# Kernel optimization log

Measured on AMD Instinct MI355X. Metric: run time of the kernel, lower is better.

The kernel has to match this reference:

```python
"""Two-layer bidirectional hybrid encoder trunk.

Layer 0: pre-RMSNorm -> 2-D neighbourhood attention (NATTEN style, learned 2-D relative
         position bias) -> residual; pre-RMSNorm -> squared-ReLU MLP -> residual.
Layer 1: pre-RMSNorm -> LongNet-style dilated sliding-window attention (3 head groups,
         partial rotary, groups merged by softmax-denominator weights) -> residual;
         pre-RMSNorm -> squared-ReLU MLP -> residual.
Final RMSNorm.

Input  x: (BATCH, SEQ, D_MODEL) float32
Output  : (BATCH, SEQ, D_MODEL)
"""
import jax, jax.numpy as jnp
from jax import lax
import numpy as np

D_MODEL = 2048
BATCH = 2
SEQ = 16384
DEPTH = 2

GRID_W = 64
HEAD_DIM = 128
NA_HEADS = D_MODEL // HEAD_DIM
NA_WIN_ROWS = 8
NA_WIN_COLS = 16
DIL_GROUPS = ((128, 1), (512, 4), (2048, 16))
DIL_HEADS = 8
ROPE_THETA = 500000.0
ROPE_DIM = HEAD_DIM // 4
D_FF = 4 * D_MODEL
N_MIXERS = 2
BLOCK_Q = 128
EPS = 1e-6
NEG = -1e30


def rms_norm(x, g):
    xf = x.astype(jnp.float32)
    y = xf * lax.rsqrt(jnp.mean(xf * xf, axis=-1, keepdims=True) + EPS)
    return (y * g.astype(jnp.float32)).astype(x.dtype)


def sq_relu_mlp(h, w1, w2):
    return jnp.square(jax.nn.relu(h @ w1)) @ w2


def neighbourhood_attention(h, w_qkv, rpb, w_o):
    """2-D neighbourhood attention over the (ROWS, GRID_W) token grid.
    h: (B, T, D); w_qkv: (D, 3*NA_HEADS*HEAD_DIM); rpb: (NA_HEADS, 2*NA_WIN_ROWS-1, 2*NA_WIN_COLS-1)."""
    B, T, _ = h.shape
    rows = T // GRID_W
    kh = min(NA_WIN_ROWS, rows)
    kw = NA_WIN_COLS
    qkv = (h @ w_qkv).reshape(B, rows, GRID_W, 3, NA_HEADS, HEAD_DIM)
    q = qkv[:, :, :, 0] * (HEAD_DIM ** -0.5)
    k = qkv[:, :, :, 1]
    v = qkv[:, :, :, 2]
    cols = np.arange(GRID_W)
    col_start = np.clip(cols - kw // 2, 0, GRID_W - kw)
    col_mask = (cols[None, :] >= col_start[:, None]) & (cols[None, :] < col_start[:, None] + kw)
    col_idx = np.clip(cols[None, :] - cols[:, None] + NA_WIN_COLS - 1, 0, 2 * NA_WIN_COLS - 2)
    rpb_cols = rpb[:, :, col_idx].transpose(0, 2, 1, 3)
    mask = jnp.asarray(col_mask)[:, None, :]

    def one_row(r):
        rs = jnp.clip(r - kh // 2, 0, rows - kh)
        q_r = lax.dynamic_index_in_dim(q, r, axis=1, keepdims=False)
        k_r = lax.dynamic_slice_in_dim(k, rs, kh, axis=1)
        v_r = lax.dynamic_slice_in_dim(v, rs, kh, axis=1)
        row_off = rs + jnp.arange(kh) - r
        bias = jnp.take(rpb_cols, row_off + NA_WIN_ROWS - 1, axis=2)
        s = jnp.einsum('bqhd,brwhd->bhqrw', q_r, k_r).astype(jnp.float32)
        s = s + bias.astype(jnp.float32)[None]
        s = jnp.where(mask, s, NEG)
        p = jax.nn.softmax(s, axis=(-2, -1))
        return jnp.einsum('bhqrw,brwhd->bqhd', p.astype(v.dtype), v_r)

    out = lax.map(one_row, jnp.arange(rows))
    out = out.transpose(1, 0, 2, 3, 4).reshape(B, T, NA_HEADS * HEAD_DIM)
    return out @ w_o


def apply_partial_rotary(x, cos, sin):
    """x: (B, T, H, hd); rotary (half-split) on the first ROPE_DIM dims."""
    half = ROPE_DIM // 2
    x1 = x[..., :half]
    x2 = x[..., half:ROPE_DIM]
    return jnp.concatenate([x1 * cos - x2 * sin, x2 * cos + x1 * sin, x[..., ROPE_DIM:]], axis=-1)


def banded_attention(q, k, v, half):
    """Bidirectional sliding-window attention along axis -2 with |i-j| <= half.
    q (pre-scaled), k, v: (..., L, hd). Returns o (..., L, hd) and log-sum-exp (..., L)."""
    L, hd = q.shape[-2], q.shape[-1]
    lead = q.shape[:-2]
    nl = len(lead)
    qb = min(BLOCK_Q, L)
    nb = -(-L // qb)
    pad = nb * qb - L
    qp = jnp.pad(q, [(0, 0)] * nl + [(0, pad), (0, 0)]).reshape(*lead, nb, qb, hd)
    kp = jnp.pad(k, [(0, 0)] * nl + [(half, half + pad), (0, 0)])
    vp = jnp.pad(v, [(0, 0)] * nl + [(half, half + pad), (0, 0)])
    idx = np.arange(nb)[:, None] * qb + np.arange(qb + 2 * half)[None, :]
    kb = jnp.take(kp, idx, axis=-2)
    vb = jnp.take(vp, idx, axis=-2)
    qpos = np.arange(nb)[:, None] * qb + np.arange(qb)[None, :]
    kpos = idx - half
    valid = ((np.abs(kpos[:, None, :] - qpos[:, :, None]) <= half)
             & (kpos[:, None, :] >= 0) & (kpos[:, None, :] < L))
    s = jnp.einsum('...nqd,...nkd->...nqk', qp, kb).astype(jnp.float32)
    s = jnp.where(jnp.asarray(valid), s, NEG)
    lse = jax.nn.logsumexp(s, axis=-1)
    p = jnp.exp(s - lse[..., None])
    o = jnp.einsum('...nqk,...nkd->...nqd', p.astype(v.dtype), vb)
    o = o.reshape(*lead, nb * qb, hd)[..., :L, :]
    lse = lse.reshape(*lead, nb * qb)[..., :L]
    return o, lse


def dilated_attention(h, w_qkv, w_o):
    """LongNet-style mixture of dilated bidirectional windows.
    h: (B, T, D); w_qkv: (D, G*3*DIL_HEADS*HEAD_DIM); w_o: (DIL_HEADS*HEAD_DIM, D)."""
    B, T, _ = h.shape
    G = len(DIL_GROUPS)
    qkv = (h @ w_qkv).reshape(B, T, G, 3, DIL_HEADS, HEAD_DIM)
    pos = jnp.arange(T, dtype=jnp.float32)
    inv_freq = ROPE_THETA ** (-jnp.arange(0, ROPE_DIM, 2, dtype=jnp.float32) / ROPE_DIM)
    ang = pos[:, None] * inv_freq[None, :]
    cos = jnp.cos(ang)[:, None, :].astype(h.dtype)
    sin = jnp.sin(ang)[:, None, :].astype(h.dtype)
    outs, lses = [], []
    for g, (window, dil) in enumerate(DIL_GROUPS):
        L = T // dil
        n_side = (window // 2) // dil

        def split(t):
            return t.reshape(B, L, dil, DIL_HEADS, HEAD_DIM).transpose(0, 3, 2, 1, 4)

        q = apply_partial_rotary(qkv[:, :, g, 0], cos, sin) * (HEAD_DIM ** -0.5)
        k = apply_partial_rotary(qkv[:, :, g, 1], cos, sin)
        v = qkv[:, :, g, 2]
        o, lse = banded_attention(split(q), split(k), split(v), n_side)
        outs.append(o.transpose(0, 3, 2, 1, 4).reshape(B, T, DIL_HEADS, HEAD_DIM))
        lses.append(lse.transpose(0, 3, 2, 1).reshape(B, T, DIL_HEADS))
    wts = jax.nn.softmax(jnp.stack(lses, axis=0), axis=0)
    o = jnp.einsum('gbth,gbthd->bthd', wts.astype(h.dtype), jnp.stack(outs, axis=0))
    return o.reshape(B, T, DIL_HEADS * HEAD_DIM) @ w_o


def setup_inputs(seed: int = 0) -> dict:
    key = jax.random.key(seed)
    ks = jax.random.split(key, 16)
    f32 = jnp.float32
    G = len(DIL_GROUPS)

    def w(k, shape, fan_in):
        return jax.random.normal(k, shape, f32) * (fan_in ** -0.5)

    def gain(k):
        return 1.0 + 0.02 * jax.random.normal(k, (D_MODEL,), f32)

    return {
        "x": jax.random.normal(ks[0], (BATCH, SEQ, D_MODEL), f32),
        "na_norm": gain(ks[1]),
        "na_wqkv": w(ks[2], (D_MODEL, 3 * NA_HEADS * HEAD_DIM), D_MODEL),
        "na_rpb": 0.1 * jax.random.normal(ks[3], (NA_HEADS, 2 * NA_WIN_ROWS - 1, 2 * NA_WIN_COLS - 1), f32),
        "na_wo": w(ks[4], (NA_HEADS * HEAD_DIM, D_MODEL), NA_HEADS * HEAD_DIM),
        "ffn0_norm": gain(ks[5]),
        "ffn0_w1": w(ks[6], (D_MODEL, D_FF), D_MODEL),
        "ffn0_w2": w(ks[7], (D_FF, D_MODEL), D_FF),
        "dil_norm": gain(ks[8]),
        "dil_wqkv": w(ks[9], (D_MODEL, G * 3 * DIL_HEADS * HEAD_DIM), D_MODEL),
        "dil_wo": w(ks[10], (DIL_HEADS * HEAD_DIM, D_MODEL), DIL_HEADS * HEAD_DIM),
        "ffn1_norm": gain(ks[11]),
        "ffn1_w1": w(ks[12], (D_MODEL, D_FF), D_MODEL),
        "ffn1_w2": w(ks[13], (D_FF, D_MODEL), D_FF),
        "final_norm": gain(ks[14]),
    }


def reference(x, na_norm, na_wqkv, na_rpb, na_wo, ffn0_norm, ffn0_w1, ffn0_w2,
              dil_norm, dil_wqkv, dil_wo, ffn1_norm, ffn1_w1, ffn1_w2, final_norm):
    mixer_norms = (na_norm, dil_norm)
    ffns = ((ffn0_norm, ffn0_w1, ffn0_w2), (ffn1_norm, ffn1_w1, ffn1_w2))
    for i in range(DEPTH):
        m = i % N_MIXERS
        hn = rms_norm(x, mixer_norms[m])
        if m == 0:
            x = x + neighbourhood_attention(hn, na_wqkv, na_rpb, na_wo)
        else:
            x = x + dilated_attention(hn, dil_wqkv, dil_wo)
        g, w1, w2 = ffns[i]
        x = x + sq_relu_mlp(rms_norm(x, g), w1, w2)
    return rms_norm(x, final_norm)
```

## Files before the change

kernel.hip:

```cpp
#include <hip/hip_runtime.h>
#include <hip/hip_cooperative_groups.h>
#include <cstdio>
#include <cstdint>
#include <cmath>
namespace cg = cooperative_groups;
namespace pg8 {
#define PG8_LAS __attribute__((address_space(3)))
typedef unsigned short bf16_t;
typedef short bf16x8 __attribute__((ext_vector_type(8)));
typedef float f32x4 __attribute__((ext_vector_type(4)));
typedef unsigned u32x4 __attribute__((ext_vector_type(4)));
constexpr int BM = 256, BK = 64, HALF = 128, HTB = HALF * BK * 2  , STAGE_BYTES = 8 * HTB, NXCD = 8, WGM = 8;

__host__ __device__ __forceinline__ int lds_byte(int r, int c) { const int st = (r >> 4) * 2 + (c >> 5), rr = r & 15, cc = c & 31, ob = rr * 64 + cc * 2; return st * 1024 + (ob ^ (((ob >> 9) & 1) << 5)); }
__host__ __device__ __forceinline__ void stage_rc(int b, int& R, int& C) { const int st = b / 1024, sb = b % 1024, swz = sb ^ (((sb >> 9) & 1) << 5); R = (st >> 1) * 16 + swz / 64; C = (st & 1) * 32 + (swz % 64) / 2; }
__host__ __device__ __forceinline__ int perm32(int rho) { const int n = rho >> 4, i = rho & 15; return 8 * (i >> 2) + 4 * n + (i & 3); }

struct Unit { int pm, pn; };
struct Gemm { const bf16_t* A; const bf16_t* Bt; int M, N, K, lda; };

struct StaticOrder {
    int nM, nN, nwg, G, c, wgm;
    __host__ __device__ void init(int M, int N, int G_, int c_) { nM = M / BM; nN = N / BM; nwg = nM * nN; G = G_; c = c_; wgm = WGM; }
    __host__ __device__ bool next(int i, Unit& u) const {
// ... 247 lines not shown
__device__ __forceinline__ void softmax_pv(f32x16& st, const unsigned (&trB)[2], St& S) {
    float mx = st[0];
#pragma unroll
    for (int i = 1; i < 16; ++i) mx = fmaxf(mx, st[i]);
    mx = fmaxf(mx, __shfl_xor(mx, 32));
    const float mn = fmaxf(S.m, mx), alpha = __builtin_amdgcn_exp2f(S.m - mn);
    float rs = 0.f;
#pragma unroll
    for (int i = 0; i < 16; ++i) { st[i] = __builtin_amdgcn_exp2f(st[i] - mn); rs += st[i]; }
    rs += __shfl_xor(rs, 32);
    S.l = S.l * alpha + rs;
    if (__builtin_amdgcn_ballot_w64(mn > S.m) != 0ull) {
#pragma unroll
        for (int db = 0; db < 4; ++db)
#pragma unroll
            for (int i = 0; i < 16; ++i) S.O[db][i] *= alpha;
    }
    S.m = mn;
    asm volatile("" ::: "memory");
    unsigned tb0 = trB[0], tb1 = trB[1]; asm volatile("" : "+v"(tb0), "+v"(tb1));
#pragma unroll
    for (int s = 0; s < 2; ++s) {
        u32x4 pw; pw.x = cvtpk(st[8 * s + 0], st[8 * s + 1]); pw.y = cvtpk(st[8 * s + 2], st[8 * s + 3]); pw.z = cvtpk(st[8 * s + 4], st[8 * s + 5]); pw.w = cvtpk(st[8 * s + 6], st[8 * s + 7]);
        const bf16x8 pf = __builtin_bit_cast(bf16x8, pw);
#pragma unroll
        for (int db = 0; db < 4; ++db) {
            const s16x4 a0 = vtr((ALDS const unsigned char*)((tb0 ^ (unsigned)(db << 6)) + 4096u * s)), a1 = vtr((ALDS const unsigned char*)((tb1 ^ (unsigned)(db << 6)) + 4096u * s));
            const bf16x8 vf = {a0[0], a0[1], a0[2], a0[3], a1[0], a1[1], a1[2], a1[3]};
            S.O[db] = __builtin_amdgcn_mfma_f32_32x32x16_bf16(vf, pf, S.O[db], 0, 0, 0);
        }
    }
    asm volatile("" ::: "memory");
}
__device__ __forceinline__ void softmax_pv2(f32x16& s0, f32x16& s1, const unsigned (&trA)[2], const unsigned (&trB)[2], St& S) {
    float mx = fmaxf(s0[0], s1[0]);
#pragma unroll
    for (int i = 1; i < 16; ++i) mx = fmaxf(mx, fmaxf(s0[i], s1[i]));
    mx = fmaxf(mx, __shfl_xor(mx, 32));
    const float mn = fmaxf(S.m, mx), alpha = __builtin_amdgcn_exp2f(S.m - mn);
    float rs = 0.f;
#pragma unroll
    for (int i = 0; i < 16; ++i) { s0[i] = __builtin_amdgcn_exp2f(s0[i] - mn); s1[i] = __builtin_amdgcn_exp2f(s1[i] - mn); rs += s0[i] + s1[i]; }
    rs += __shfl_xor(rs, 32);
    S.l = S.l * alpha + rs;
    if (__builtin_amdgcn_ballot_w64(mn > S.m) != 0ull) {
#pragma unroll
        for (int db = 0; db < 4; ++db)
#pragma unroll
            for (int i = 0; i < 16; ++i) S.O[db][i] *= alpha;
    }
    S.m = mn;
    asm volatile("" ::: "memory");
    unsigned a0 = trA[0], a1 = trA[1], b0 = trB[0], b1 = trB[1]; asm volatile("" : "+v"(a0), "+v"(a1), "+v"(b0), "+v"(b1));
#pragma unroll
    for (int tl = 0; tl < 2; ++tl)
#pragma unroll
    for (int s = 0; s < 2; ++s) {
        const f32x16& st = tl ? s1 : s0; const unsigned t0 = tl ? b0 : a0, t1 = tl ? b1 : a1;
        u32x4 pw; pw.x = cvtpk(st[8 * s + 0], st[8 * s + 1]); pw.y = cvtpk(st[8 * s + 2], st[8 * s + 3]); pw.z = cvtpk(st[8 * s + 4], st[8 * s + 5]); pw.w = cvtpk(st[8 * s + 6], st[8 * s + 7]);
        const bf16x8 pf = __builtin_bit_cast(bf16x8, pw);
#pragma unroll
        for (int db = 0; db < 4; ++db) {
            const s16x4 v0 = vtr((ALDS const unsigned char*)((t0 ^ (unsigned)(db << 6)) + 4096u * s)), v1 = vtr((ALDS const unsigned char*)((t1 ^ (unsigned)(db << 6)) + 4096u * s));
            const bf16x8 vf = {v0[0], v0[1], v0[2], v0[3], v1[0], v1[1], v1[2], v1[3]};
            S.O[db] = __builtin_amdgcn_mfma_f32_32x32x16_bf16(vf, pf, S.O[db], 0, 0, 0);
        }
    }
    asm volatile("" ::: "memory");
}
#define ATT_BASES(ldsbase) \
    const unsigned klb = (ldsbase) + (unsigned)(wave * 16384), vlb = klb + 8192u; const int lq = lane >> 4, chn = lane & 15; \
    const unsigned kC = klb + (unsigned)(r32 * 256 + (((r32 & 15) ^ hh) << 4)); \
    const unsigned kD = klb + (unsigned)(lq * 256 + ((chn ^ lq) << 4)); \
    const unsigned vE = vlb + (unsigned)(lq * 256 + ((chn ^ (lq << 2)) << 4)); \
    const unsigned oW = klb + (unsigned)(r32 * 256 + ((r32 & 15) << 4) + 8 * hh);     \
    unsigned trB[2]; { const int g_ = (lane >> 4) & 1, q_ = (lane & 15) >> 2, p_ = lane & 3; \
        _Pragma("unroll") for (int u = 0; u < 2; ++u) trB[u] = vlb + voff(8 * u + 4 * hh + q_, 2 * g_ + (p_ >> 1)) + 8u * (unsigned)(p_ & 1); }
#define ATT_Q_DMA() do { unsigned qo_ = kD - klb; asm volatile("" : "+v"(qo_) :: "memory");     \
        _Pragma("unroll") for (int c = 0; c < 8; ++c) \
        __builtin_amdgcn_global_load_lds((const unsigned*)(qb + 1024 * c + (qo_ ^ (unsigned)((c & 3) << 6))), (ALDS unsigned*)(klb + 1024u * c), 16, 0, 0); } while (0)
#define ATT_Q_FRAGS() do { asm volatile("s_waitcnt vmcnt(16)" ::: "memory"); \
        { unsigned kC_ = kC; asm volatile("" : "+v"(kC_)); _Pragma("unroll") for (int d0 = 0; d0 < 8; ++d0) qf[d0] = *(const ALDS bf16x8*)(kC_ ^ (unsigned)(d0 << 5)); } \
        asm volatile("s_waitcnt lgkmcnt(0)" : "+v"(qf[0]), "+v"(qf[1]), "+v"(qf[2]), "+v"(qf[3]), "+v"(qf[4]), "+v"(qf[5]), "+v"(qf[6]), "+v"(qf[7]) :: "memory"); } while (0)
#define ATT_STAGE_K() do { unsigned kD_ = kD; asm volatile("" : "+v"(kD_));     \
        _Pragma("unroll") for (int c = 0; c < 8; ++c) *(ALDS u32x4*)((kD_ ^ (unsigned)((c & 3) << 6)) + 1024u * c) = kr[c]; asm volatile("" ::: "memory"); } while (0)
#define ATT_STAGE_V() do { unsigned vE_ = vE; asm volatile("" : "+v"(vE_)); asm volatile("" ::: "memory"); \
        _Pragma("unroll") for (int c = 0; c < 8; ++c) *(ALDS u32x4*)((vE_ ^ (unsigned)((c & 3) << 4)) + 1024u * c) = vr[c]; asm volatile("" ::: "memory"); } while (0)
#define ATT_QK() do { bf16x8 kf_[8]; unsigned kC_ = kC; asm volatile("" : "+v"(kC_)); _Pragma("unroll") for (int d0 = 0; d0 < 8; ++d0) kf_[d0] = *(const ALDS bf16x8*)(kC_ ^ (unsigned)(d0 << 5)); \
        asm volatile("s_waitcnt lgkmcnt(0)" : "+v"(kf_[0]), "+v"(kf_[1]), "+v"(kf_[2]), "+v"(kf_[3]), "+v"(kf_[4]), "+v"(kf_[5]), "+v"(kf_[6]), "+v"(kf_[7]) :: "memory"); \
        st = (f32x16){0.f,0.f,0.f,0.f,0.f,0.f,0.f,0.f,0.f,0.f,0.f,0.f,0.f,0.f,0.f,0.f}; \
        _Pragma("unroll") for (int d0 = 0; d0 < 8; ++d0) st = __builtin_amdgcn_mfma_f32_32x32x16_bf16(kf_[d0], qf[d0], st, 0, 0, 0); } while (0)

__device__ __forceinline__ void na_phase(const bf16* qkv, bf16* out, const float* rpb, ldsp lds, int vcu, int G, int tid_in) {
    int tid_ = tid_in; asm volatile("" : "+v"(tid_)); const int tid = tid_, lane = tid & 63, wave = __builtin_amdgcn_readfirstlane(tid >> 6), r32 = lane & 31, hh = lane >> 5;
    ALDS float* tb = (ALDS float*)(lds + 131072);
    for (int i = tid; i < 16 * 465; i += 512) tb[i] = rpb[i] * LOG2E;
    __syncthreads();
    constexpr size_t PITCH = 128, PLANE = pg8::PLANE; constexpr int NUNITS = 2048;
    const int per = (NUNITS + G - 1) / G; const int u_lo = vcu * per, u_hi = (u_lo + per < NUNITS) ? u_lo + per : NUNITS;
    const int w4 = wave & 3, lq = lane >> 4, chn = lane & 15;
    const unsigned sb = (unsigned)(unsigned long)lds + (unsigned)(w4 * 32768);
    const int ntot = (u_hi - u_lo) * 20;
#define NA_GEOM(it_) const int U_ = u_lo + ((it_) >> 1), j = (it_) & 1; int bh_, rq_; \
        if (G == 256) { const int x_ = vcu >> 5, c_ = vcu & 31, i_ = U_ - u_lo; bh_ = x_ * 4 + (i_ >> 1); rq_ = (i_ & 1) * 32 + c_; } else { bh_ = U_ >> 6; rq_ = U_ & 63; } \
        const int b = bh_ >> 4, h = bh_ & 15, row = 4 * rq_ + w4, tokb = b * 16384, rs = min(max(row - 4, 0), 248);
    if (wave >= 4) {
        const unsigned lane_off = (unsigned)(lq * (int)(PITCH * 2) + chn * 16);
        const unsigned kDl = (unsigned)(lq * 256 + ((chn ^ lq) << 4)), vEl = (unsigned)(lq * 256 + ((chn ^ (lq << 2)) << 4));
        u32x4 kr[16], vr[16];
#define NAL_LOAD(n_, o_) do { const int it_ = (n_) / 10, t_ = (n_) - 10 * it_; NA_GEOM(it_) \
            const char* kb_ = (const char*)(qkv + (size_t)(16 + h) * PLANE); const char* vb_ = (const char*)(qkv + (size_t)(32 + h) * PLANE); \
            const int rg_ = t_ / 5, cb_ = t_ - 5 * rg_, kr0_ = rs + 4 * rg_, kc0_ = 8 * (cb_ + 3 * j); \
            _Pragma("unroll") for (int c = 0; c < 8; ++c) { const int uo_ = (tokb + (kr0_ + (c >> 1)) * 64 + kc0_ + 4 * (c & 1)) * (int)(PITCH * 2); \
                kr[(o_) + c] = *(const u32x4*)((kb_ + (long)uo_) + lane_off); vr[(o_) + c] = *(const u32x4*)((vb_ + (long)uo_) + lane_off); } } while (0)
        if (ntot > 0) { NAL_LOAD(0, 0); NAL_LOAD(1, 8); }
#pragma unroll 1
        for (int n = 0; n < ntot; n += 2) {
#pragma unroll
            for (int tl = 0; tl < 2; ++tl) { unsigned kD_ = sb + (unsigned)(tl * 16384) + kDl, vE_ = sb + (unsigned)(tl * 16384) + 8192u + vEl; asm volatile("" : "+v"(kD_), "+v"(vE_));
#pragma unroll
              for (int c = 0; c < 8; ++c) { *(ALDS u32x4*)((kD_ ^ (unsigned)((c & 3) << 6)) + 1024u * c) = kr[8 * tl + c]; *(ALDS u32x4*)((vE_ ^ (unsigned)((c & 3) << 4)) + 1024u * c) = vr[8 * tl + c]; } }
            asm volatile("s_waitcnt lgkmcnt(0)" ::: "memory"); __builtin_amdgcn_s_barrier(); asm volatile("" ::: "memory");
            if (n + 2 < ntot) { NAL_LOAD(n + 2, 0); NAL_LOAD(n + 3, 8); }
            asm volatile("" ::: "memory"); __builtin_amdgcn_s_barrier(); asm volatile("" ::: "memory");
        }
#undef NAL_LOAD
        return;
    }
    const unsigned kCl = (unsigned)(r32 * 256 + (((r32 & 15) ^ hh) << 4));
    const unsigned oWl = (unsigned)(r32 * 256 + ((r32 & 15) << 4) + 8 * hh);
    unsigned trl[2]; { const int g_ = (lane >> 4) & 1, q_ = (lane & 15) >> 2, p_ = lane & 3;
#pragma unroll
        for (int u = 0; u < 2; ++u) trl[u] = voff(8 * u + 4 * hh + q_, 2 * g_ + (p_ >> 1)) + 8u * (unsigned)(p_ & 1); }
    const int nitems = (u_hi - u_lo) * 2;
#pragma unroll 1
    for (int it = 0; it < nitems; ++it) {
        NA_GEOM(it)
        const int qc = 32 * j + r32, cs = min(max(qc - 8, 0), 48);
        const ALDS float* tbh = tb + h * 465;
        const bf16* qp = qkv + (size_t)h * PLANE + (size_t)(tokb + row * 64 + qc) * PITCH + 8 * hh;
        bf16x8 qf[8];
#pragma unroll
        for (int d0 = 0; d0 < 8; ++d0) qf[d0] = *(const bf16x8*)(qp + 16 * d0);
        St S; S.m = NEGBIG; S.l = 0.f;
#pragma unroll
        for (int db = 0; db < 4; ++db)
#pragma unroll
            for (int i = 0; i < 16; ++i) S.O[db][i] = 0.f;
        f32x16 st0, st1;
#define NAC_QK(ST, SLOT) do { bf16x8 kf_[8]; unsigned kC_ = (SLOT) + kCl; asm volatile("" : "+v"(kC_)); \
            _Pragma("unroll") for (int d0 = 0; d0 < 8; ++d0) kf_[d0] = *(const ALDS bf16x8*)(kC_ ^ (unsigned)(d0 << 5)); \
            asm volatile("s_waitcnt lgkmcnt(0)" : "+v"(kf_[0]), "+v"(kf_[1]), "+v"(kf_[2]), "+v"(kf_[3]), "+v"(kf_[4]), "+v"(kf_[5]), "+v"(kf_[6]), "+v"(kf_[7]) :: "memory"); \
            ST = (f32x16){0.f,0.f,0.f,0.f,0.f,0.f,0.f,0.f,0.f,0.f,0.f,0.f,0.f,0.f,0.f,0.f}; \
            _Pragma("unroll") for (int d0 = 0; d0 < 8; ++d0) ST = __builtin_amdgcn_mfma_f32_32x32x16_bf16(kf_[d0], qf[d0], ST, 0, 0, 0); } while (0)
#define NAC_MASK(ST, TT) do { const int t_ = (TT); const int rg = t_ / 5, cb = t_ - 5 * rg, kr0 = rs + 4 * rg, kc0 = 8 * (cb + 3 * j); const int drb = kr0 - row + 7, kcb = kc0 + 4 * hh; \
            _Pragma("unroll") for (int hf = 0; hf < 4; ++hf) { float bvv[4]; \
                _Pragma("unroll") for (int e = 0; e < 4; ++e) { const int dc = min(max(kcb + e - qc + 15, 0), 30); bvv[e] = tbh[(drb + hf) * 31 + dc]; } \
                asm volatile("" : "+v"(bvv[0]), "+v"(bvv[1]), "+v"(bvv[2]), "+v"(bvv[3])); \
                _Pragma("unroll") for (int e = 0; e < 4; ++e) { const int i = 4 * hf + e; ST[i] = ((unsigned)(kcb + e - cs) < 16u) ? ST[i] + bvv[e] : NEGBIG; } } } while (0)
        const float inv_dummy = 0.f; (void)inv_dummy;
#pragma unroll 1
        for (int p2 = 0; p2 < 5; ++p2) {
            asm volatile("" ::: "memory"); __builtin_amdgcn_s_barrier(); asm volatile("" ::: "memory");
            NAC_QK(st0, sb); NAC_QK(st1, sb + 16384u);
            NAC_MASK(st0, 2 * p2); NAC_MASK(st1, 2 * p2 + 1);
            const unsigned trA[2] = {sb + 8192u + trl[0], sb + 8192u + trl[1]}, trBB[2] = {sb + 16384u + 8192u + trl[0], sb + 16384u + 8192u + trl[1]};
            softmax_pv2(st0, st1, trA, trBB, S);
            if (p2 < 4) { asm volatile("s_waitcnt lgkmcnt(0)" ::: "memory"); __builtin_amdgcn_s_barrier(); asm volatile("" ::: "memory"); }
        }
#undef NAC_QK
#undef NAC_MASK
        const float inv = 1.0f / S.l; const unsigned ob = sb + 16384u;
        { unsigned oW_ = ob + oWl; asm volatile("" : "+v"(oW_) :: "memory");
#pragma unroll
          for (int db = 0; db < 4; ++db)
#pragma unroll
            for (int g4 = 0; g4 < 4; ++g4) {
                u32x2 w; w.x = cvtpk(S.O[db][4 * g4] * inv, S.O[db][4 * g4 + 1] * inv); w.y = cvtpk(S.O[db][4 * g4 + 2] * inv, S.O[db][4 * g4 + 3] * inv);
                *(ALDS u32x2*)(oW_ ^ (unsigned)((4 * db + g4) << 4)) = w; } }
        asm volatile("" ::: "memory");
#pragma unroll
        for (int c = 0; c < 8; ++c) { const int qrow = 4 * c + lq, chunk = (chn ^ lq) ^ ((c & 3) << 2);
            const u32x4 w = *(const ALDS u32x4*)(ob + 16u * (unsigned)lane + 1024u * c);
            *(u32x4*)(out + (size_t)(tokb + row * 64 + 32 * j + qrow) * 2048 + h * 128 + chunk * 8) = w; }
        asm volatile("s_waitcnt lgkmcnt(0)" ::: "memory"); __builtin_amdgcn_s_barrier(); asm volatile("" ::: "memory");
    }
#undef NA_GEOM
}

__device__ __forceinline__ void dil_phase(const bf16* qkv, bf16* scratch, bf16* merged, ldsp lds, int vcu, int G, int tid_in) {
    int tid_ = tid_in; asm volatile("" : "+v"(tid_)); const int tid = tid_, lane = tid & 63, wave = __builtin_amdgcn_readfirstlane(tid >> 6), r32 = lane & 31, hh = lane >> 5;
    ATT_BASES((unsigned)(unsigned long)lds); ALDS float* lse = (ALDS float*)(lds + 131072);
    constexpr size_t PITCH = 128, PLANE = pg8::PLANE; constexpr int NUNITS = 512;
    const int per = (NUNITS + G - 1) / G; const int u_lo = vcu * per, u_hi = (u_lo + per < NUNITS) ? u_lo + per : NUNITS;
    for (int U = u_lo; U < u_hi; ++U) {
        const int b = U >> 8, head = (U >> 5) & 7, T0 = 512 * (U & 31), tokb = b * 16384;
#pragma unroll 1
        for (int k = 0; k < 6; ++k) {
            const int it = k * 8 + wave, g = it >> 4, sub = it & 15;
            const int shift = 2 * g, L = 16384 >> shift;
            const int r = (g == 0) ? 0 : (g == 1) ? (sub & 3) : sub;
            const int m0 = (g == 0) ? (T0 + 32 * sub) : (g == 1) ? ((T0 >> 2) + 32 * (sub >> 2)) : (T0 >> 4);
            const int mq = m0 + r32, tq = (mq << shift) + r;
            const int rbase = tokb + (r << (14 - shift));
            const char* qb = (const char*)(qkv + (size_t)((g * 3 + 0) * 8 + head) * PLANE + (size_t)(rbase + m0) * PITCH);
            ATT_Q_DMA();
            const char* kb = (const char*)(qkv + (size_t)((g * 3 + 1) * 8 + head) * PLANE); const char* vb = (const char*)(qkv + (size_t)((g * 3 + 2) * 8 + head) * PLANE);
            const unsigned lane_off = (unsigned)((lane >> 4) * (int)(PITCH * 2) + (lane & 15) * 16);
            St S; S.m = NEGBIG; S.l = 0.f;
#pragma unroll
            for (int db = 0; db < 4; ++db)
#pragma unroll
                for (int i = 0; i < 16; ++i) S.O[db][i] = 0.f;
            u32x4 kr[8], vr[8]; f32x16 st;
#define DIL_LOAD(t, dst, src) do { const int mk0_ = m0 - 64 + 32 * (t); \
            _Pragma("unroll") for (int c = 0; c < 8; ++c) { const int uo_ = (rbase + mk0_ + 4 * c) * (int)(PITCH * 2); dst[c] = *(const u32x4*)((src + (long)uo_) + lane_off); } } while (0)
            DIL_LOAD(0, kr, kb); DIL_LOAD(0, vr, vb);
            bf16x8 qf[8];
            ATT_Q_FRAGS();
#pragma unroll 1
// ... 189 lines not shown
        if (old + 1u == (gen + 1u) * nloc) {
            __builtin_amdgcn_fence(__ATOMIC_RELEASE, "agent");
            asm volatile("s_waitcnt vmcnt(0)" ::: "memory");
            const unsigned og = xb_add(&bar[XB_TOP], 1u);
            const unsigned tg = og / nx;
            if (og + 1u == (tg + 1u) * nx) xb_add(&bar[XB_TOPGEN], 1u);
            else XB_SPIN(xb_ld(&bar[XB_TOPGEN]) == tg, bar);
            __builtin_amdgcn_fence(__ATOMIC_ACQUIRE, "agent");
            xb_add(&bar[XB_XGEN(b.x)], 1u);
            asm volatile("s_waitcnt vmcnt(0)" ::: "memory");
        } else {
            XB_SPIN(xb_ld(&bar[XB_XGEN(b.x)]) == gen, bar);
            __builtin_amdgcn_fence(__ATOMIC_ACQUIRE, "agent");
            asm volatile("s_waitcnt vmcnt(0)" ::: "memory");
        }
    }
    __syncthreads();
}

__device__ __forceinline__ int fresh_tid(int wave) { int l = (int)__builtin_amdgcn_mbcnt_hi(~0u, __builtin_amdgcn_mbcnt_lo(~0u, 0u)); asm volatile("" : "+v"(l)); return wave * 64 + l; }
struct Args { const float* in[15]; float* out; unsigned char* ws; float invf[16]; };

__global__ void __launch_bounds__(NWAVES * 64, 2) mk_fwd(Args args) {
    extern __shared__ __attribute__((aligned(16))) unsigned char lds[];
    cg::grid_group grid = cg::this_grid();
    LAS unsigned char* L = (LAS unsigned char*)lds;
    const int wave = __builtin_amdgcn_readfirstlane((int)threadIdx.x >> 6);
#define TID() fresh_tid(wave)
    const int G = gridDim.x, bx = blockIdx.x, vcu = (G % 8 == 0) ? (bx % 8) * (G / 8) + bx / 8 : bx;
    const int gw = vcu * NWAVES + wave, NGW = G * NWAVES;
    unsigned char* ws = args.ws;
    pg8::u64* ss = (pg8::u64*)(ws + WS_SS); float* cst = (float*)(ws + WS_COS); float* snt = (float*)(ws + WS_SIN);
    bf16* XA = (bf16*)(ws + WS_XA); bf16* XB = (bf16*)(ws + WS_XB); bf16* BIG = (bf16*)(ws + WS_BIG);
    const float* x = args.in[0]; float* out = args.out;
    const float QS = 0.08838834764831845f * 1.4426950408889634f;
    LAS float* scr = (LAS float*)(L + wave * 16384);

    {
        const int tid = TID(), lane = tid & 63;
        if (tid < 16) ((LAS unsigned*)(L + BARST_OFF))[tid] = 0u;
        if (bx == 0) for (int i = tid; i < XCD_BAR_WORDS; i += NWAVES * 64) ((unsigned*)(ws + WS_BAR))[i] = 0u;
        const int gt = bx * (NWAVES * 64) + tid, NGT = G * NWAVES * 64;
        for (int i = gt; i < 4 * TOK; i += NGT) ss[TOK + i] = 0ull;
        for (int i = gt; i < SEQ * 16; i += NGT) { const int t = i >> 4, f = i & 15; const float ang = (float)t * args.invf[f]; float s_, c_; sincos_d((double)ang, s_, c_); cst[i] = c_; snt[i] = s_; }
        for (int m = gw; m < TOK; m += 2 * NGW) {
            const f32x4* xr0 = (const f32x4*)(x + (size_t)m * DM) + lane; const f32x4* xr1 = xr0 + (size_t)NGW * (DM / 4); f32x4 v0[8], v1[8]; float s0 = 0.f, s1 = 0.f;
#pragma unroll
            for (int j = 0; j < 8; ++j) { v0[j] = xr0[64 * j]; v1[j] = xr1[64 * j]; }
#pragma unroll
            for (int j = 0; j < 8; ++j) { s0 += (v0[j][0] * v0[j][0] + v0[j][1] * v0[j][1]) + (v0[j][2] * v0[j][2] + v0[j][3] * v0[j][3]); s1 += (v1[j][0] * v1[j][0] + v1[j][1] * v1[j][1]) + (v1[j][2] * v1[j][2] + v1[j][3] * v1[j][3]); }
            s0 = wave_sum(s0); s1 = wave_sum(s1);
            v2u* o0 = (v2u*)(XA + (size_t)m * DM) + lane; v2u* o1 = o0 + (size_t)NGW * (DM / 4);
#pragma unroll
            for (int j = 0; j < 8; ++j) { v2u w; w.x = pg8::cvt_pk_bf16(v0[j][0], v0[j][1]); w.y = pg8::cvt_pk_bf16(v0[j][2], v0[j][3]); o0[64 * j] = w; w.x = pg8::cvt_pk_bf16(v1[j][0], v1[j][1]); w.y = pg8::cvt_pk_bf16(v1[j][2], v1[j][3]); o1[64 * j] = w; }
            if (lane == 0) { ss[m] = (pg8::u64)(s0 * pg8::SS_SCALE); ss[m + NGW] = (pg8::u64)(s1 * pg8::SS_SCALE); }
        }
        convert_matrix(args.in[2], DM, NQKV0, (bf16*)(ws + WS_WQKV0), args.in[1], 1, QS, scr, gw, NGW, lane);
        convert_matrix(args.in[4], DM, DM, (bf16*)(ws + WS_WO0), nullptr, 0, 1.f, scr, gw, NGW, lane);
        convert_matrix(args.in[6], DM, DFF, (bf16*)(ws + WS_W10), args.in[5], 0, 1.f, scr, gw, NGW, lane);
        convert_matrix(args.in[7], DFF, DM, (bf16*)(ws + WS_W20), nullptr, 0, 1.f, scr, gw, NGW, lane);
        convert_matrix(args.in[9], DM, NQKV1, (bf16*)(ws + WS_WQKV1), args.in[8], 2, QS, scr, gw, NGW, lane);
    }
    grid.sync();
    const XcdBarrier xbar = xcd_barrier_post((unsigned*)(ws + WS_BAR), (volatile LAS unsigned*)(L + BARST_OFF));
    {
        pg8::Gemm g{XA, (const bf16*)(ws + WS_WQKV0), TOK, NQKV0, DM, DM}; pg8::StaticOrder S; S.init(TOK, NQKV0, G, bx);
        fill_rstd(L, S, ss, TID());
        pg8::EpiRowScale<0, 1> E{BIG, NQKV0, ss, L};
        pg8::gemm_phase<pg8::EpiRowScale<0, 1>, pg8::StaticOrder, true, true>(L, g, S, E, TID());
    }
    xcd_barrier(xbar);
    att::na_phase(BIG, XA, args.in[3], L, vcu, G, TID());
    xcd_barrier(xbar);
    {
        pg8::Gemm g{XA, (const bf16*)(ws + WS_WO0), TOK, DM, DM, DM}; pg8::StaticOrder S; S.init(TOK, DM, G, bx); S.wgm = 4;
        pg8::EpiResid<true> E{x, XB, ss + TOK, L};
        pg8::gemm_phase<pg8::EpiResid<true>, pg8::StaticOrder, true, true>(L, g, S, E, TID());
    }
    xcd_barrier(xbar);
    {
        pg8::Gemm g{XB, (const bf16*)(ws + WS_W10), TOK, DFF, DM, DM}; pg8::StaticOrder S; S.init(TOK, DFF, G, bx);
        fill_rstd(L, S, ss + TOK, TID());
        pg8::EpiRowScale<1, 0> E{BIG, LDH, ss + TOK, L};
        pg8::gemm_phase<pg8::EpiRowScale<1, 0>, pg8::StaticOrder, true, true>(L, g, S, E, TID());
    }
    xcd_barrier(xbar);
    {
        pg8::Gemm g{BIG, (const bf16*)(ws + WS_W20), TOK, DM, DFF, LDH}; pg8::StaticOrder S; S.init(TOK, DM, G, bx); S.wgm = 4;
        pg8::EpiResid<false> E{XB, XA, ss + 2 * TOK, L};
        pg8::gemm_phase<pg8::EpiResid<false>, pg8::StaticOrder, true, true>(L, g, S, E, TID());
    }
    xcd_barrier(xbar);
    {
        const int lane = TID() & 63;
        convert_matrix(args.in[10], 1024, DM, (bf16*)(ws + WS_WO1), nullptr, 0, 1.f, scr, gw, NGW, lane);
        convert_matrix(args.in[12], DM, DFF, (bf16*)(ws + WS_W11), args.in[11], 0, 1.f, scr, gw, NGW, lane);
        convert_matrix(args.in[13], DFF, DM, (bf16*)(ws + WS_W21), nullptr, 0, 1.f, scr, gw, NGW, lane);
        __syncthreads();
        pg8::Gemm g{XA, (const bf16*)(ws + WS_WQKV1), TOK, NQKV1, DM, DM}; pg8::StaticOrder S; S.init(TOK, NQKV1, G, bx);
        fill_rstd(L, S, ss + 2 * TOK, TID());
        pg8::EpiQkvRope E{BIG, NQKV1, ss + 2 * TOK, cst, snt, L};
        pg8::gemm_phase<pg8::EpiQkvRope, pg8::StaticOrder, true, true>(L, g, S, E, TID());
    }
    xcd_barrier(xbar);
    att::dil_phase(BIG, (bf16*)out + (size_t)bx * (3 * 512 * 128), XB, L, vcu, G, TID());
    xcd_barrier(xbar);
    {
        pg8::Gemm g{XB, (const bf16*)(ws + WS_WO1), TOK, DM, 1024, 1024}; pg8::StaticOrder S; S.init(TOK, DM, G, bx); S.wgm = 4;
        pg8::EpiResid<false> E{XA, XA, ss + 3 * TOK, L};
        pg8::gemm_phase<pg8::EpiResid<false>, pg8::StaticOrder, true, true>(L, g, S, E, TID());
    }
    xcd_barrier(xbar);
    {
        pg8::Gemm g{XA, (const bf16*)(ws + WS_W11), TOK, DFF, DM, DM}; pg8::StaticOrder S; S.init(TOK, DFF, G, bx);
        fill_rstd(L, S, ss + 3 * TOK, TID());
        pg8::EpiRowScale<1, 0> E{BIG, LDH, ss + 3 * TOK, L};
        pg8::gemm_phase<pg8::EpiRowScale<1, 0>, pg8::StaticOrder, true, true>(L, g, S, E, TID());
    }
    xcd_barrier(xbar);
    {
        pg8::Gemm g{BIG, (const bf16*)(ws + WS_W21), TOK, DM, DFF, LDH}; pg8::StaticOrder S; S.init(TOK, DM, G, bx); S.wgm = 4;
        pg8::EpiResid<false> E{XA, XA, ss + 4 * TOK, L};
        pg8::gemm_phase<pg8::EpiResid<false>, pg8::StaticOrder, true, true>(L, g, S, E, TID());
    }
    xcd_barrier(xbar);
    {
        const int lane = TID() & 63;
        const float* gf = args.in[14]; const pg8::u64* ss4 = ss + 4 * TOK;
        for (int m0 = gw; m0 < TOK; m0 += 2 * NGW) {
            v4u bb[2][4]; float rs[2];
#pragma unroll
            for (int q = 0; q < 2; ++q) { const int m = m0 + q * NGW; const v4u* xr = (const v4u*)(XA + (size_t)m * DM) + lane; rs[q] = pg8::rstd_of(ss4, m);
#pragma unroll
                for (int j = 0; j < 4; ++j) bb[q][j] = xr[64 * j]; }
            const f32x4* gr = (const f32x4*)gf;
#pragma unroll
            for (int q = 0; q < 2; ++q) { f32x4* orow = (f32x4*)(out + (size_t)(m0 + q * NGW) * DM);
#pragma unroll
                for (int j = 0; j < 4; ++j) { const v4u b = bb[q][j]; const int c4 = (64 * j + lane) * 2;
                    const f32x4 v0 = {__uint_as_float(b.x << 16), __uint_as_float(b.x & 0xffff0000u), __uint_as_float(b.y << 16), __uint_as_float(b.y & 0xffff0000u)};
                    const f32x4 v1 = {__uint_as_float(b.z << 16), __uint_as_float(b.z & 0xffff0000u), __uint_as_float(b.w << 16), __uint_as_float(b.w & 0xffff0000u)};
                    orow[c4] = v0 * rs[q] * gr[c4]; orow[c4 + 1] = v1 * rs[q] * gr[c4 + 1]; } }
        }
    }
}

extern "C" void kernel_launch(void* const* d_in, const int* in_sizes, int n_in, void* d_out, int out_size, void* d_ws, size_t ws_size, hipStream_t stream) {
    static int grid = 0;
    if (grid == 0) {
        if (n_in != 15 || in_sizes[0] != TOK * DM || out_size != TOK * DM || ws_size < WS_END + 32 * MiB) { fprintf(stderr, "kernel_launch: unexpected shapes / workspace (n_in %d, ws %zu); nothing launched\n", n_in, ws_size); grid = -1; return; }
        int dev = 0, cus = 0, per_cu = 0;
        if (hipGetDevice(&dev) != hipSuccess || hipDeviceGetAttribute(&cus, hipDeviceAttributeMultiprocessorCount, dev) != hipSuccess) { grid = -1; return; }
        if (hipFuncSetAttribute((const void*)mk_fwd, hipFuncAttributeMaxDynamicSharedMemorySize, LDS_BYTES) != hipSuccess) { fprintf(stderr, "kernel_launch: hipFuncSetAttribute failed\n"); grid = -1; return; }
        if (hipOccupancyMaxActiveBlocksPerMultiprocessor(&per_cu, (const void*)mk_fwd, NWAVES * 64, LDS_BYTES) != hipSuccess || per_cu < 1) { fprintf(stderr, "kernel_launch: occupancy query gave %d\n", per_cu); per_cu = 1; }
// ... 13 lines not shown
```

Baseline: 6.593 ms.

## Overlap weight conversion with neighbourhood attention using idle waves

The neighbourhood-attention phase drops its producer/consumer split, where waves 4-7 loaded K/V tiles into LDS for waves 0-3. Each of waves 0-3 now loads its own K/V with register prefetch and no block barriers. The freed waves 4-7 convert most fp32 weight matrices to bf16 during attention, instead of doing it in the prologue and before the layer-1 QKV GEMM. Layer-1 converted weights go into spare space in the output buffer, which is overwritten later. This hides conversion time behind attention, at the cost of less latency hiding for K/V loads inside attention.

```diff
diff --git a/kernel.hip b/kernel.hip
--- a/kernel.hip
+++ b/kernel.hip
@@ -303,42 +303,6 @@
     }
     asm volatile("" ::: "memory");
 }
-__device__ __forceinline__ void softmax_pv2(f32x16& s0, f32x16& s1, const unsigned (&trA)[2], const unsigned (&trB)[2], St& S) {
-    float mx = fmaxf(s0[0], s1[0]);
-#pragma unroll
-    for (int i = 1; i < 16; ++i) mx = fmaxf(mx, fmaxf(s0[i], s1[i]));
-    mx = fmaxf(mx, __shfl_xor(mx, 32));
-    const float mn = fmaxf(S.m, mx), alpha = __builtin_amdgcn_exp2f(S.m - mn);
-    float rs = 0.f;
-#pragma unroll
-    for (int i = 0; i < 16; ++i) { s0[i] = __builtin_amdgcn_exp2f(s0[i] - mn); s1[i] = __builtin_amdgcn_exp2f(s1[i] - mn); rs += s0[i] + s1[i]; }
-    rs += __shfl_xor(rs, 32);
-    S.l = S.l * alpha + rs;
-    if (__builtin_amdgcn_ballot_w64(mn > S.m) != 0ull) {
-#pragma unroll
-        for (int db = 0; db < 4; ++db)
-#pragma unroll
-            for (int i = 0; i < 16; ++i) S.O[db][i] *= alpha;
-    }
-    S.m = mn;
-    asm volatile("" ::: "memory");
-    unsigned a0 = trA[0], a1 = trA[1], b0 = trB[0], b1 = trB[1]; asm volatile("" : "+v"(a0), "+v"(a1), "+v"(b0), "+v"(b1));
-#pragma unroll
-    for (int tl = 0; tl < 2; ++tl)
-#pragma unroll
-    for (int s = 0; s < 2; ++s) {
-        const f32x16& st = tl ? s1 : s0; const unsigned t0 = tl ? b0 : a0, t1 = tl ? b1 : a1;
-        u32x4 pw; pw.x = cvtpk(st[8 * s + 0], st[8 * s + 1]); pw.y = cvtpk(st[8 * s + 2], st[8 * s + 3]); pw.z = cvtpk(st[8 * s + 4], st[8 * s + 5]); pw.w = cvtpk(st[8 * s + 6], st[8 * s + 7]);
-        const bf16x8 pf = __builtin_bit_cast(bf16x8, pw);
-#pragma unroll
-        for (int db = 0; db < 4; ++db) {
-            const s16x4 v0 = vtr((ALDS const unsigned char*)((t0 ^ (unsigned)(db << 6)) + 4096u * s)), v1 = vtr((ALDS const unsigned char*)((t1 ^ (unsigned)(db << 6)) + 4096u * s));
-            const bf16x8 vf = {v0[0], v0[1], v0[2], v0[3], v1[0], v1[1], v1[2], v1[3]};
-            S.O[db] = __builtin_amdgcn_mfma_f32_32x32x16_bf16(vf, pf, S.O[db], 0, 0, 0);
-        }
-    }
-    asm volatile("" ::: "memory");
-}
 #define ATT_BASES(ldsbase) \
     const unsigned klb = (ldsbase) + (unsigned)(wave * 16384), vlb = klb + 8192u; const int lq = lane >> 4, chn = lane & 15; \
     const unsigned kC = klb + (unsigned)(r32 * 256 + (((r32 & 15) ^ hh) << 4)); \
@@ -364,99 +328,69 @@
 
 __device__ __forceinline__ void na_phase(const bf16* qkv, bf16* out, const float* rpb, ldsp lds, int vcu, int G, int tid_in) {
     int tid_ = tid_in; asm volatile("" : "+v"(tid_)); const int tid = tid_, lane = tid & 63, wave = __builtin_amdgcn_readfirstlane(tid >> 6), r32 = lane & 31, hh = lane >> 5;
-    ALDS float* tb = (ALDS float*)(lds + 131072);
+    ATT_BASES((unsigned)(unsigned long)lds); ALDS float* tb = (ALDS float*)(lds + 131072);
     for (int i = tid; i < 16 * 465; i += 512) tb[i] = rpb[i] * LOG2E;
     __syncthreads();
+    if (wave >= 4) return;
     constexpr size_t PITCH = 128, PLANE = pg8::PLANE; constexpr int NUNITS = 2048;
     const int per = (NUNITS + G - 1) / G; const int u_lo = vcu * per, u_hi = (u_lo + per < NUNITS) ? u_lo + per : NUNITS;
-    const int w4 = wave & 3, lq = lane >> 4, chn = lane & 15;
-    const unsigned sb = (unsigned)(unsigned long)lds + (unsigned)(w4 * 32768);
-    const int ntot = (u_hi - u_lo) * 20;
-#define NA_GEOM(it_) const int U_ = u_lo + ((it_) >> 1), j = (it_) & 1; int bh_, rq_; \
-        if (G == 256) { const int x_ = vcu >> 5, c_ = vcu & 31, i_ = U_ - u_lo; bh_ = x_ * 4 + (i_ >> 1); rq_ = (i_ & 1) * 32 + c_; } else { bh_ = U_ >> 6; rq_ = U_ & 63; } \
-        const int b = bh_ >> 4, h = bh_ & 15, row = 4 * rq_ + w4, tokb = b * 16384, rs = min(max(row - 4, 0), 248);
-    if (wave >= 4) {
-        const unsigned lane_off = (unsigned)(lq * (int)(PITCH * 2) + chn * 16);
-        const unsigned kDl = (unsigned)(lq * 256 + ((chn ^ lq) << 4)), vEl = (unsigned)(lq * 256 + ((chn ^ (lq << 2)) << 4));
-        u32x4 kr[16], vr[16];
-#define NAL_LOAD(n_, o_) do { const int it_ = (n_) / 10, t_ = (n_) - 10 * it_; NA_GEOM(it_) \
-            const char* kb_ = (const char*)(qkv + (size_t)(16 + h) * PLANE); const char* vb_ = (const char*)(qkv + (size_t)(32 + h) * PLANE); \
-            const int rg_ = t_ / 5, cb_ = t_ - 5 * rg_, kr0_ = rs + 4 * rg_, kc0_ = 8 * (cb_ + 3 * j); \
-            _Pragma("unroll") for (int c = 0; c < 8; ++c) { const int uo_ = (tokb + (kr0_ + (c >> 1)) * 64 + kc0_ + 4 * (c & 1)) * (int)(PITCH * 2); \
-                kr[(o_) + c] = *(const u32x4*)((kb_ + (long)uo_) + lane_off); vr[(o_) + c] = *(const u32x4*)((vb_ + (long)uo_) + lane_off); } } while (0)
-        if (ntot > 0) { NAL_LOAD(0, 0); NAL_LOAD(1, 8); }
+    for (int U2 = 2 * u_lo; U2 < 2 * u_hi; ++U2) { const int U = U2 >> 1;
+        int bh_, rq_; if (G == 256) { const int x_ = vcu >> 5, c_ = vcu & 31, i_ = U - u_lo; bh_ = x_ * 4 + (i_ >> 1); rq_ = (i_ & 1) * 32 + c_; } else { bh_ = U >> 6; rq_ = U & 63; }
+        const int b = bh_ >> 4, h = bh_ & 15, row = 4 * rq_ + wave, j = U2 & 1;
+        const int tokb = b * 16384, qc = 32 * j + r32;
+        const char* qb = (const char*)(qkv + (size_t)h * PLANE + (size_t)(tokb + row * 64 + 32 * j) * PITCH);
+        ATT_Q_DMA();
+        const int rs = min(max(row - 4, 0), 248), cs = min(max(qc - 8, 0), 48);
+        const char* kb = (const char*)(qkv + (size_t)(16 + h) * PLANE); const char* vb = (const char*)(qkv + (size_t)(32 + h) * PLANE);
+        const unsigned lane_off = (unsigned)((lane >> 4) * (int)(PITCH * 2) + (lane & 15) * 16);
+        const ALDS float* tbh = tb + h * 465;
+        St S; S.m = NEGBIG; S.l = 0.f;
+#pragma unroll
+        for (int db = 0; db < 4; ++db)
+#pragma unroll
+            for (int i = 0; i < 16; ++i) S.O[db][i] = 0.f;
+        u32x4 kr[8], vr[8]; f32x16 st;
+#define NA_LOAD(t, dst, src) do { const int rg_ = (t) / 5, cb_ = (t) - 5 * rg_, kr0_ = rs + 4 * rg_, kc0_ = 8 * (cb_ + 3 * j); \
+        _Pragma("unroll") for (int c = 0; c < 8; ++c) { const int uo_ = (tokb + (kr0_ + (c >> 1)) * 64 + kc0_ + 4 * (c & 1)) * (int)(PITCH * 2); dst[c] = *(const u32x4*)((src + (long)uo_) + lane_off);     } } while (0)
+        NA_LOAD(0, kr, kb); NA_LOAD(0, vr, vb);
+        bf16x8 qf[8];
+        ATT_Q_FRAGS();
 #pragma unroll 1
-        for (int n = 0; n < ntot; n += 2) {
-#pragma unroll
-            for (int tl = 0; tl < 2; ++tl) { unsigned kD_ = sb + (unsigned)(tl * 16384) + kDl, vE_ = sb + (unsigned)(tl * 16384) + 8192u + vEl; asm volatile("" : "+v"(kD_), "+v"(vE_));
-#pragma unroll
-              for (int c = 0; c < 8; ++c) { *(ALDS u32x4*)((kD_ ^ (unsigned)((c & 3) << 6)) + 1024u * c) = kr[8 * tl + c]; *(ALDS u32x4*)((vE_ ^ (unsigned)((c & 3) << 4)) + 1024u * c) = vr[8 * tl + c]; } }
-            asm volatile("s_waitcnt lgkmcnt(0)" ::: "memory"); __builtin_amdgcn_s_barrier(); asm volatile("" ::: "memory");
-            if (n + 2 < ntot) { NAL_LOAD(n + 2, 0); NAL_LOAD(n + 3, 8); }
-            asm volatile("" ::: "memory"); __builtin_amdgcn_s_barrier(); asm volatile("" ::: "memory");
+        for (int t = 0; t < 10; ++t) {
+            ATT_STAGE_K();
+            ATT_QK();
+            if (t + 1 < 10) NA_LOAD(t + 1, kr, kb);
+            const int rg = t / 5, cb = t - 5 * rg, kr0 = rs + 4 * rg, kc0 = 8 * (cb + 3 * j);
+            const int drb = kr0 - row + 7, kcb = kc0 + 4 * hh;
+#pragma unroll
+            for (int hf = 0; hf < 4; ++hf) {
+                float bvv[4];
+#pragma unroll
+                for (int e = 0; e < 4; ++e) { const int dc = min(max(kcb + e - qc + 15, 0), 30); bvv[e] = tbh[(drb + hf) * 31 + dc]; }
+                asm volatile("" : "+v"(bvv[0]), "+v"(bvv[1]), "+v"(bvv[2]), "+v"(bvv[3]));
+#pragma unroll
+                for (int e = 0; e < 4; ++e) { const int i = 4 * hf + e; st[i] = ((unsigned)(kcb + e - cs) < 16u) ? st[i] + bvv[e] : NEGBIG; }
+            }
+            ATT_STAGE_V();
+            if (t + 1 < 10) NA_LOAD(t + 1, vr, vb);
+            softmax_pv(st, trB, S);
         }
-#undef NAL_LOAD
-        return;
-    }
-    const unsigned kCl = (unsigned)(r32 * 256 + (((r32 & 15) ^ hh) << 4));
-    const unsigned oWl = (unsigned)(r32 * 256 + ((r32 & 15) << 4) + 8 * hh);
-    unsigned trl[2]; { const int g_ = (lane >> 4) & 1, q_ = (lane & 15) >> 2, p_ = lane & 3;
-#pragma unroll
-        for (int u = 0; u < 2; ++u) trl[u] = voff(8 * u + 4 * hh + q_, 2 * g_ + (p_ >> 1)) + 8u * (unsigned)(p_ & 1); }
-    const int nitems = (u_hi - u_lo) * 2;
-#pragma unroll 1
-    for (int it = 0; it < nitems; ++it) {
-        NA_GEOM(it)
-        const int qc = 32 * j + r32, cs = min(max(qc - 8, 0), 48);
-        const ALDS float* tbh = tb + h * 465;
-        const bf16* qp = qkv + (size_t)h * PLANE + (size_t)(tokb + row * 64 + qc) * PITCH + 8 * hh;
-        bf16x8 qf[8];
-#pragma unroll
-        for (int d0 = 0; d0 < 8; ++d0) qf[d0] = *(const bf16x8*)(qp + 16 * d0);
-        St S; S.m = NEGBIG; S.l = 0.f;
+#undef NA_LOAD
+        const float inv = 1.0f / S.l;
+        asm volatile("" ::: "memory");
 #pragma unroll
         for (int db = 0; db < 4; ++db)
-#pragma unroll
-            for (int i = 0; i < 16; ++i) S.O[db][i] = 0.f;
-        f32x16 st0, st1;
-#define NAC_QK(ST, SLOT) do { bf16x8 kf_[8]; unsigned kC_ = (SLOT) + kCl; asm volatile("" : "+v"(kC_)); \
-            _Pragma("unroll") for (int d0 = 0; d0 < 8; ++d0) kf_[d0] = *(const ALDS bf16x8*)(kC_ ^ (unsigned)(d0 << 5)); \
-            asm volatile("s_waitcnt lgkmcnt(0)" : "+v"(kf_[0]), "+v"(kf_[1]), "+v"(kf_[2]), "+v"(kf_[3]), "+v"(kf_[4]), "+v"(kf_[5]), "+v"(kf_[6]), "+v"(kf_[7]) :: "memory"); \
-            ST = (f32x16){0.f,0.f,0.f,0.f,0.f,0.f,0.f,0.f,0.f,0.f,0.f,0.f,0.f,0.f,0.f,0.f}; \
-            _Pragma("unroll") for (int d0 = 0; d0 < 8; ++d0) ST = __builtin_amdgcn_mfma_f32_32x32x16_bf16(kf_[d0], qf[d0], ST, 0, 0, 0); } while (0)
-#define NAC_MASK(ST, TT) do { const int t_ = (TT); const int rg = t_ / 5, cb = t_ - 5 * rg, kr0 = rs + 4 * rg, kc0 = 8 * (cb + 3 * j); const int drb = kr0 - row + 7, kcb = kc0 + 4 * hh; \
-            _Pragma("unroll") for (int hf = 0; hf < 4; ++hf) { float bvv[4]; \
-                _Pragma("unroll") for (int e = 0; e < 4; ++e) { const int dc = min(max(kcb + e - qc + 15, 0), 30); bvv[e] = tbh[(drb + hf) * 31 + dc]; } \
-                asm volatile("" : "+v"(bvv[0]), "+v"(bvv[1]), "+v"(bvv[2]), "+v"(bvv[3])); \
-                _Pragma("unroll") for (int e = 0; e < 4; ++e) { const int i = 4 * hf + e; ST[i] = ((unsigned)(kcb + e - cs) < 16u) ? ST[i] + bvv[e] : NEGBIG; } } } while (0)
-        const float inv_dummy = 0.f; (void)inv_dummy;
-#pragma unroll 1
-        for (int p2 = 0; p2 < 5; ++p2) {
-            asm volatile("" ::: "memory"); __builtin_amdgcn_s_barrier(); asm volatile("" ::: "memory");
-            NAC_QK(st0, sb); NAC_QK(st1, sb + 16384u);
-            NAC_MASK(st0, 2 * p2); NAC_MASK(st1, 2 * p2 + 1);
-            const unsigned trA[2] = {sb + 8192u + trl[0], sb + 8192u + trl[1]}, trBB[2] = {sb + 16384u + 8192u + trl[0], sb + 16384u + 8192u + trl[1]};
-            softmax_pv2(st0, st1, trA, trBB, S);
-            if (p2 < 4) { asm volatile("s_waitcnt lgkmcnt(0)" ::: "memory"); __builtin_amdgcn_s_barrier(); asm volatile("" ::: "memory"); }
-        }
-#undef NAC_QK
-#undef NAC_MASK
-        const float inv = 1.0f / S.l; const unsigned ob = sb + 16384u;
-        { unsigned oW_ = ob + oWl; asm volatile("" : "+v"(oW_) :: "memory");
-#pragma unroll
-          for (int db = 0; db < 4; ++db)
 #pragma unroll
             for (int g4 = 0; g4 < 4; ++g4) {
                 u32x2 w; w.x = cvtpk(S.O[db][4 * g4] * inv, S.O[db][4 * g4 + 1] * inv); w.y = cvtpk(S.O[db][4 * g4 + 2] * inv, S.O[db][4 * g4 + 3] * inv);
-                *(ALDS u32x2*)(oW_ ^ (unsigned)((4 * db + g4) << 4)) = w; } }
+                *(ALDS u32x2*)(oW ^ (unsigned)((4 * db + g4) << 4)) = w; }
         asm volatile("" ::: "memory");
 #pragma unroll
         for (int c = 0; c < 8; ++c) { const int qrow = 4 * c + lq, chunk = (chn ^ lq) ^ ((c & 3) << 2);
-            const u32x4 w = *(const ALDS u32x4*)(ob + 16u * (unsigned)lane + 1024u * c);
+            const u32x4 w = *(const ALDS u32x4*)(klb + 16u * (unsigned)lane + 1024u * c);
             *(u32x4*)(out + (size_t)(tokb + row * 64 + 32 * j + qrow) * 2048 + h * 128 + chunk * 8) = w; }
-        asm volatile("s_waitcnt lgkmcnt(0)" ::: "memory"); __builtin_amdgcn_s_barrier(); asm volatile("" ::: "memory");
-    }
-#undef NA_GEOM
+        asm volatile("" ::: "memory");
+    }
 }
 
 __device__ __forceinline__ void dil_phase(const bf16* qkv, bf16* scratch, bf16* merged, ldsp lds, int vcu, int G, int tid_in) {
@@ -712,6 +646,7 @@
     unsigned char* ws = args.ws;
     pg8::u64* ss = (pg8::u64*)(ws + WS_SS); float* cst = (float*)(ws + WS_COS); float* snt = (float*)(ws + WS_SIN);
     bf16* XA = (bf16*)(ws + WS_XA); bf16* XB = (bf16*)(ws + WS_XB); bf16* BIG = (bf16*)(ws + WS_BIG);
+    bf16* W_O1 = (bf16*)((unsigned char*)args.out + 128 * MiB); bf16* W_11 = (bf16*)((unsigned char*)args.out + 132 * MiB); bf16* W_21 = (bf16*)((unsigned char*)args.out + 164 * MiB);
     const float* x = args.in[0]; float* out = args.out;
     const float QS = 0.08838834764831845f * 1.4426950408889634f;
     LAS float* scr = (LAS float*)(L + wave * 16384);
@@ -736,10 +671,6 @@
             if (lane == 0) { ss[m] = (pg8::u64)(s0 * pg8::SS_SCALE); ss[m + NGW] = (pg8::u64)(s1 * pg8::SS_SCALE); }
         }
         convert_matrix(args.in[2], DM, NQKV0, (bf16*)(ws + WS_WQKV0), args.in[1], 1, QS, scr, gw, NGW, lane);
-        convert_matrix(args.in[4], DM, DM, (bf16*)(ws + WS_WO0), nullptr, 0, 1.f, scr, gw, NGW, lane);
-        convert_matrix(args.in[6], DM, DFF, (bf16*)(ws + WS_W10), args.in[5], 0, 1.f, scr, gw, NGW, lane);
-        convert_matrix(args.in[7], DFF, DM, (bf16*)(ws + WS_W20), nullptr, 0, 1.f, scr, gw, NGW, lane);
-        convert_matrix(args.in[9], DM, NQKV1, (bf16*)(ws + WS_WQKV1), args.in[8], 2, QS, scr, gw, NGW, lane);
     }
     grid.sync();
     const XcdBarrier xbar = xcd_barrier_post((unsigned*)(ws + WS_BAR), (volatile LAS unsigned*)(L + BARST_OFF));
@@ -751,6 +682,16 @@
     }
     xcd_barrier(xbar);
     att::na_phase(BIG, XA, args.in[3], L, vcu, G, TID());
+    if (wave >= 4) {
+        const int lane = TID() & 63, gw4 = vcu * 4 + (wave - 4), NGW4 = G * 4;
+        convert_matrix(args.in[4], DM, DM, (bf16*)(ws + WS_WO0), nullptr, 0, 1.f, scr, gw4, NGW4, lane);
+        convert_matrix(args.in[6], DM, DFF, (bf16*)(ws + WS_W10), args.in[5], 0, 1.f, scr, gw4, NGW4, lane);
+        convert_matrix(args.in[7], DFF, DM, (bf16*)(ws + WS_W20), nullptr, 0, 1.f, scr, gw4, NGW4, lane);
+        convert_matrix(args.in[9], DM, NQKV1, (bf16*)(ws + WS_WQKV1), args.in[8], 2, QS, scr, gw4, NGW4, lane);
+        convert_matrix(args.in[10], 1024, DM, W_O1, nullptr, 0, 1.f, scr, gw4, NGW4, lane);
+        convert_matrix(args.in[12], DM, DFF, W_11, args.in[11], 0, 1.f, scr, gw4, NGW4, lane);
+        convert_matrix(args.in[13], DFF, DM, W_21, nullptr, 0, 1.f, scr, gw4, NGW4, lane);
+    }
     xcd_barrier(xbar);
     {
         pg8::Gemm g{XA, (const bf16*)(ws + WS_WO0), TOK, DM, DM, DM}; pg8::StaticOrder S; S.init(TOK, DM, G, bx); S.wgm = 4;
@@ -772,11 +713,6 @@
     }
     xcd_barrier(xbar);
     {
-        const int lane = TID() & 63;
-        convert_matrix(args.in[10], 1024, DM, (bf16*)(ws + WS_WO1), nullptr, 0, 1.f, scr, gw, NGW, lane);
-        convert_matrix(args.in[12], DM, DFF, (bf16*)(ws + WS_W11), args.in[11], 0, 1.f, scr, gw, NGW, lane);
-        convert_matrix(args.in[13], DFF, DM, (bf16*)(ws + WS_W21), nullptr, 0, 1.f, scr, gw, NGW, lane);
-        __syncthreads();
         pg8::Gemm g{XA, (const bf16*)(ws + WS_WQKV1), TOK, NQKV1, DM, DM}; pg8::StaticOrder S; S.init(TOK, NQKV1, G, bx);
         fill_rstd(L, S, ss + 2 * TOK, TID());
         pg8::EpiQkvRope E{BIG, NQKV1, ss + 2 * TOK, cst, snt, L};
@@ -786,20 +722,20 @@
     att::dil_phase(BIG, (bf16*)out + (size_t)bx * (3 * 512 * 128), XB, L, vcu, G, TID());
     xcd_barrier(xbar);
     {
-        pg8::Gemm g{XB, (const bf16*)(ws + WS_WO1), TOK, DM, 1024, 1024}; pg8::StaticOrder S; S.init(TOK, DM, G, bx); S.wgm = 4;
+        pg8::Gemm g{XB, W_O1, TOK, DM, 1024, 1024}; pg8::StaticOrder S; S.init(TOK, DM, G, bx); S.wgm = 4;
         pg8::EpiResid<false> E{XA, XA, ss + 3 * TOK, L};
         pg8::gemm_phase<pg8::EpiResid<false>, pg8::StaticOrder, true, true>(L, g, S, E, TID());
     }
     xcd_barrier(xbar);
     {
-        pg8::Gemm g{XA, (const bf16*)(ws + WS_W11), TOK, DFF, DM, DM}; pg8::StaticOrder S; S.init(TOK, DFF, G, bx);
+        pg8::Gemm g{XA, W_11, TOK, DFF, DM, DM}; pg8::StaticOrder S; S.init(TOK, DFF, G, bx);
         fill_rstd(L, S, ss + 3 * TOK, TID());
         pg8::EpiRowScale<1, 0> E{BIG, LDH, ss + 3 * TOK, L};
         pg8::gemm_phase<pg8::EpiRowScale<1, 0>, pg8::StaticOrder, true, true>(L, g, S, E, TID());
     }
     xcd_barrier(xbar);
     {
-        pg8::Gemm g{BIG, (const bf16*)(ws + WS_W21), TOK, DM, DFF, LDH}; pg8::StaticOrder S; S.init(TOK, DM, G, bx); S.wgm = 4;
+        pg8::Gemm g{BIG, W_21, TOK, DM, DFF, LDH}; pg8::StaticOrder S; S.init(TOK, DM, G, bx); S.wgm = 4;
         pg8::EpiResid<false> E{XA, XA, ss + 4 * TOK, L};
         pg8::gemm_phase<pg8::EpiResid<false>, pg8::StaticOrder, true, true>(L, g, S, E, TID());
     }
```

Result: no change. 6.569 ms (-0.4%).
